# Kernel optimization log

Hardware: AMD Instinct MI355X
Metric: run time of the kernel (lower is better)

## Reference

```python
"""Hybrid decoder trunk: 4 pre-RMSNorm residual layers, each with one parallel-head-group token-mixing
sub-layer (forgetting attention | causal Conformer convolution module | HGRN2 gated linear recurrence)
and a dense SwiGLU FFN, followed by a final RMSNorm.

Inputs:  x (BATCH, SEQ, D_MODEL) float32 plus per-layer parameters stacked on a leading DEPTH axis.
Output:  (BATCH, SEQ, D_MODEL).
"""
import jax, jax.numpy as jnp
from jax import lax

D_MODEL = 1024
BATCH = 4
SEQ = 8192
DEPTH = 4

HEAD_DIM = 64
ATT_HEADS = 6
D_ATT = ATT_HEADS * HEAD_DIM
D_CONV = 256
CONV_WIDTH = 31
HGRN_HEADS = 6
D_HGRN = HGRN_HEADS * HEAD_DIM
D_MIX = D_ATT + D_CONV + D_HGRN
D_FF = -(-8 * D_MODEL // (3 * 256)) * 256
Q_BLOCK = 128
CHUNK = 64
IN_SIZES = (D_ATT, D_ATT, D_ATT, ATT_HEADS, 2 * D_CONV, D_HGRN, D_HGRN, D_HGRN, D_HGRN)
D_IN = D_ATT * 3 + ATT_HEADS + 2 * D_CONV + D_HGRN * 4
RMS_EPS = 1e-6
LN_EPS = 1e-5


def _split_points():
    pts, acc = [], 0
    for s in IN_SIZES[:-1]:
        acc += s
        pts.append(acc)
    return pts


def _rmsnorm(x, g):
    xf = x.astype(jnp.float32)
    y = xf * lax.rsqrt(jnp.mean(xf * xf, axis=-1, keepdims=True) + RMS_EPS)
    return (y * g.astype(jnp.float32)).astype(x.dtype)


def _layernorm(x, g, b):
    xf = x.astype(jnp.float32)
    mu = jnp.mean(xf, axis=-1, keepdims=True)
    xc = xf - mu
    var = jnp.mean(xc * xc, axis=-1, keepdims=True)
    y = xc * lax.rsqrt(var + LN_EPS)
    return (y * g.astype(jnp.float32) + b.astype(jnp.float32)).astype(x.dtype)


def _heads(t, n):
    B, T, _ = t.shape
    return t.reshape(B, T, n, -1).transpose(0, 2, 1, 3)


def _merge(t):
    B, H, T, Dh = t.shape
    return t.transpose(0, 2, 1, 3).reshape(B, T, H * Dh)


def forgetting_attention(q, k, v, log_f):
    """FoX: softmax(q.k/sqrt(d) + c_t - c_s) with c = cumsum(log f), causal, 128-query blocks.
    q, k, v: (B, H, T, Dh); log_f: (B, H, T) float32."""
    B, H, T, Dh = q.shape
    nb = T // Q_BLOCK
    c = jnp.cumsum(log_f.astype(jnp.float32), axis=-1)
    qb = q.reshape(B, H, nb, Q_BLOCK, Dh).transpose(2, 0, 1, 3, 4)
    cb = c.reshape(B, H, nb, Q_BLOCK).transpose(2, 0, 1, 3)
    kpos = jnp.arange(T)
    scale = HEAD_DIM ** -0.5

    def one_block(args):
        i, q_i, c_i = args
        s = jnp.einsum('bhqd,bhkd->bhqk', q_i, k).astype(jnp.float32) * scale
        s = s + (c_i[..., :, None] - c[..., None, :])
        qpos = i * Q_BLOCK + jnp.arange(Q_BLOCK)
        causal = kpos[None, :] <= qpos[:, None]
        s = jnp.where(causal, s, -jnp.inf)
        p = jax.nn.softmax(s, axis=-1).astype(v.dtype)
        return jnp.einsum('bhqk,bhkd->bhqd', p, v)

    o = lax.map(one_block, (jnp.arange(nb), qb, cb))
    return o.transpose(1, 2, 0, 3, 4).reshape(B, H, T, Dh)


def conformer_conv(u, conv_w, conv_b, ln_g, ln_b):
    """Causal Conformer convolution module body: GLU -> depthwise conv (width 31, left-padded)
    -> LayerNorm over channels -> swish. u: (B, T, 2*D_CONV) pointwise-projected input.
    The closing pointwise projection is this group's block of the shared output projection."""
    a, gate = jnp.split(u, 2, axis=-1)
    h = a * jax.nn.sigmoid(gate)
    h = lax.conv_general_dilated(
        h, conv_w[:, None, :], window_strides=(1,), padding=[(CONV_WIDTH - 1, 0)],
        dimension_numbers=('NWC', 'WIO', 'NWC'), feature_group_count=D_CONV) + conv_b
    h = _layernorm(h, ln_g, ln_b)
    return jax.nn.silu(h)


def hgrn2_recurrence(q, k, v, log_f):
    """S_t = diag(f_t) S_{t-1} + k_t^T v_t,  o_t = q_t S_t, chunkwise (intra-chunk pairwise decays,
    inter-chunk state carried by lax.scan). q, k, log_f: (B, H, T, Dk); v: (B, H, T, Dv); float32."""
    B, H, T, Dk = q.shape
    Dv = v.shape[-1]
    nc = T // CHUNK

    def to_chunks(t):
        return t.reshape(B, H, nc, CHUNK, t.shape[-1]).transpose(2, 0, 1, 3, 4)

    tri = jnp.tril(jnp.ones((CHUNK, CHUNK), dtype=bool))

    def step(S, inp):
        q_c, k_c, v_c, g_c = inp
        b = jnp.cumsum(g_c, axis=-2)
        diff = b[..., :, None, :] - b[..., None, :, :]
        decay = jnp.exp(jnp.where(tri[:, :, None], diff, -jnp.inf))
        a = jnp.einsum('bhtd,bhtsd,bhsd->bhts', q_c, decay, k_c)
        o = (jnp.einsum('bhts,bhsv->bhtv', a, v_c)
             + jnp.einsum('bhtd,bhdv->bhtv', q_c * jnp.exp(b), S))
        b_end = b[..., -1:, :]
        S = (jnp.exp(b_end[..., 0, :])[..., None] * S
             + jnp.einsum('bhsd,bhsv->bhdv', k_c * jnp.exp(b_end - b), v_c))
        return S, o

    S0 = jnp.zeros((B, H, Dk, Dv), jnp.float32)
    _, o = lax.scan(step, S0, (to_chunks(q), to_chunks(k), to_chunks(v), to_chunks(log_f)))
    return o.transpose(1, 2, 0, 3, 4).reshape(B, H, T, Dv)


def setup_inputs(seed: int = 0) -> dict:
    key = jax.random.key(seed)
    ks = jax.random.split(key, 16)
    f32 = jnp.float32

    def nrm(k, shape, scale):
        return jax.random.normal(k, shape, f32) * scale

    res_scale = (2 * DEPTH) ** -0.5
    return {
        "x": nrm(ks[0], (BATCH, SEQ, D_MODEL), 1.0),
        "norm_mix_g": 1.0 + nrm(ks[1], (DEPTH, D_MODEL), 0.02),
        "w_in": nrm(ks[2], (DEPTH, D_MODEL, D_IN), D_MODEL ** -0.5),
        "fgate_b": 2.0 + nrm(ks[3], (DEPTH, ATT_HEADS), 0.1),
        "conv_w": nrm(ks[4], (DEPTH, CONV_WIDTH, D_CONV), CONV_WIDTH ** -0.5),
        "conv_b": nrm(ks[5], (DEPTH, D_CONV), 0.02),
        "conv_ln_g": 1.0 + nrm(ks[6], (DEPTH, D_CONV), 0.02),
        "conv_ln_b": nrm(ks[7], (DEPTH, D_CONV), 0.02),
        "hgrn_lb_logits": nrm(ks[8], (DEPTH, D_HGRN), 0.5),
        "hgrn_norm_g": 1.0 + nrm(ks[9], (DEPTH, HEAD_DIM), 0.02),
        "w_out": nrm(ks[10], (DEPTH, D_MIX, D_MODEL), D_MIX ** -0.5 * res_scale),
        "norm_ffn_g": 1.0 + nrm(ks[11], (DEPTH, D_MODEL), 0.02),
        "w_ffn_in": nrm(ks[12], (DEPTH, D_MODEL, 2 * D_FF), D_MODEL ** -0.5),
        "w_ffn_out": nrm(ks[13], (DEPTH, D_FF, D_MODEL), D_FF ** -0.5 * res_scale),
        "norm_final_g": 1.0 + nrm(ks[14], (D_MODEL,), 0.02),
    }


def reference(x, norm_mix_g, w_in, fgate_b, conv_w, conv_b, conv_ln_g, conv_ln_b,
              hgrn_lb_logits, hgrn_norm_g, w_out, norm_ffn_g, w_ffn_in, w_ffn_out, norm_final_g):
    f32 = jnp.float32
    lb_all = jnp.cumsum(jax.nn.softmax(hgrn_lb_logits.astype(f32), axis=0), axis=0)
    lb_all = lb_all - lb_all[0:1]
    split_pts = _split_points()

    for l in range(DEPTH):
        h = _rmsnorm(x, norm_mix_g[l])
        z = h @ w_in[l]
        q_a, k_a, v_a, f_a, c_in, q_h, f_h, i_h, g_h = jnp.split(z, split_pts, axis=-1)

        log_fa = jax.nn.log_sigmoid(f_a.astype(f32) + fgate_b[l].astype(f32)).transpose(0, 2, 1)
        att = _merge(forgetting_attention(_heads(q_a, ATT_HEADS), _heads(k_a, ATT_HEADS),
                                          _heads(v_a, ATT_HEADS), log_fa))

        cnv = conformer_conv(c_in, conv_w[l], conv_b[l], conv_ln_g[l], conv_ln_b[l])

        lb = lb_all[l]
        f = lb + (1.0 - lb) * jax.nn.sigmoid(f_h.astype(f32))
        o_h = hgrn2_recurrence(_heads(q_h.astype(f32), HGRN_HEADS), _heads(1.0 - f, HGRN_HEADS),
                               _heads(i_h.astype(f32), HGRN_HEADS), _heads(jnp.log(f), HGRN_HEADS))
        o_h = _rmsnorm(o_h, hgrn_norm_g[l])
        hg = _merge(o_h).astype(x.dtype) * jax.nn.silu(g_h)

        mix = jnp.concatenate([att.astype(x.dtype), cnv.astype(x.dtype), hg], axis=-1) @ w_out[l]
        x = x + mix

        h = _rmsnorm(x, norm_ffn_g[l])
        gate, up = jnp.split(h @ w_ffn_in[l], 2, axis=-1)
        x = x + (jax.nn.silu(gate) * up) @ w_ffn_out[l]

    return _rmsnorm(x, norm_final_g)
```

## Files before the change

kernel.hip:

```cpp
#include <hip/hip_runtime.h>
#include <hip/hip_cooperative_groups.h>
#include <cstdio>
#include <cstdint>
namespace cg = cooperative_groups;
__device__ __forceinline__ int opaque_tid() { int t = threadIdx.x; asm volatile("" : "+v"(t)); return t; }
namespace pg8 {
#define PG8_LAS __attribute__((address_space(3)))
typedef unsigned short bf16_t;
typedef short bf16x8 __attribute__((ext_vector_type(8)));
typedef float f32x4 __attribute__((ext_vector_type(4)));
typedef unsigned u32x4 __attribute__((ext_vector_type(4)));
constexpr int BM = 256, BK = 64, HALF = 128, HTB = HALF * BK * 2  , STAGE_BYTES = 8 * HTB, NXCD = 8, WGM = 8;

__host__ __device__ __forceinline__ int lds_byte(int r, int c) { const int st = (r >> 4) * 2 + (c >> 5), rr = r & 15, cc = c & 31, ob = rr * 64 + cc * 2; return st * 1024 + (ob ^ (((ob >> 9) & 1) << 5)); }
__host__ __device__ __forceinline__ void stage_rc(int b, int& R, int& C) { const int st = b / 1024, sb = b % 1024, swz = sb ^ (((sb >> 9) & 1) << 5); R = (st >> 1) * 16 + swz / 64; C = (st & 1) * 32 + (swz % 64) / 2; }
__host__ __device__ __forceinline__ int perm32(int rho) { const int n = rho >> 4, i = rho & 15; return 8 * (i >> 2) + 4 * n + (i & 3); }

struct Unit { int pm, pn; };
struct Gemm { const bf16_t* A; const bf16_t* Bt; int M, N, K; };

struct StaticOrder {
    int nM, nN, nwg, G, c;
    __host__ __device__ void init(int M, int N, int G_, int c_) { nM = M / BM; nN = N / BM; nwg = nM * nN; G = G_; c = c_; }
    __host__ __device__ bool next(int i, Unit& u) const {
// ... 134 lines not shown
typedef float f32x4 __attribute__((ext_vector_type(4)));
typedef float f32x16 __attribute__((ext_vector_type(16)));
typedef unsigned u32x4 __attribute__((ext_vector_type(4)));
typedef unsigned u32x2 __attribute__((ext_vector_type(2)));
typedef float f32x2_t __attribute__((ext_vector_type(2)));
typedef __bf16 bf16x2_t __attribute__((ext_vector_type(2)));

constexpr int NBATCH = 4, T = 8192, D = 1024, DEPTH = 4, M = NBATCH * T;
constexpr int DIN = 3206, NIN = 3328, DFF = 2816, NFF = 5632;
constexpr int ZP = 2816, ZFP = 512;
constexpr int Z_QA = 0, Z_KA = 384, Z_VA = 768, Z_CV = 1152, Z_QH = 1664, Z_IH = 2048, Z_GH = 2432;
constexpr int ZF_FH = 0, ZF_FA = 384;
constexpr int MIX_ATT = 0, MIX_CNV = 384, MIX_HG = 640;
constexpr float LOG2E = 1.4426950408889634f;
constexpr float QSCALE = 0.125f * LOG2E;
constexpr int NHITEM = NBATCH * 6 * 128;
constexpr size_t MiB = 1u << 20;
constexpr size_t WS_WIN = 1 * MiB, WS_WOUT = 27 * MiB, WS_WFI = 35 * MiB, WS_WFO = 79 * MiB, WS_Z = 101 * MiB, WS_ZF = 277 * MiB, WS_XB = 341 * MiB,
                 WS_MIX = 405 * MiB, WS_KT = 469 * MiB, WS_SSQ = 493 * MiB, WS_CS = 495 * MiB, WS_KPM = 496 * MiB, WS_EM = 497 * MiB, WS_EE = 498 * MiB, WS_END = 499 * MiB;
constexpr int LDS_BYTES = 135168;

struct Args {
    const float *x, *norm_mix_g, *w_in, *fgate_b, *conv_w, *conv_b, *conv_ln_g, *conv_ln_b, *lb_logits, *hgrn_norm_g, *w_out, *norm_ffn_g, *w_ffn_in, *w_ffn_out, *norm_final_g;
    float* out; unsigned char* ws;
};

__device__ __forceinline__ unsigned cvtpk(float lo, float hi) { f32x2_t v = {lo, hi}; bf16x2_t b = __builtin_convertvector(v, bf16x2_t); return __builtin_bit_cast(unsigned, b); }
__device__ __forceinline__ float bf2f(unsigned short u) { return __uint_as_float((unsigned)u << 16); }
__device__ __forceinline__ float bflo(unsigned u) { return __uint_as_float(u << 16); }
__device__ __forceinline__ float bfhi(unsigned u) { return __uint_as_float(u & 0xffff0000u); }
__device__ __forceinline__ unsigned short f2bf(float f) { return (unsigned short)(cvtpk(f, 0.f) & 0xffffu); }
__device__ __forceinline__ float fast_rcp(float x) { return __builtin_amdgcn_rcpf(x); }
__device__ __forceinline__ float sigmoidf_(float x) { return fast_rcp(1.f + __expf(-x)); }
__device__ __forceinline__ float siluf_(float x) { return x * fast_rcp(1.f + __expf(-x)); }
__device__ __forceinline__ int crow(int r, int hi) { return (r & 3) + 8 * (r >> 2) + 4 * hi; }
__device__ __forceinline__ s16x4 trread(const LAS unsigned char* p) { typedef short v4i16_t __attribute__((ext_vector_type(4))); return __builtin_bit_cast(s16x4, __builtin_amdgcn_ds_read_tr16_b64_v4i16((LAS v4i16_t*)p)); }
__device__ __forceinline__ bf16x8 cat8(s16x4 lo, s16x4 hi) { return (bf16x8){lo[0], lo[1], lo[2], lo[3], hi[0], hi[1], hi[2], hi[3]}; }
__device__ __forceinline__ float wave_sum(float v) {
#pragma unroll
    for (int o = 1; o < 64; o <<= 1) v += __shfl_xor(v, o);
    return v;
}

__device__ __forceinline__ float row_rstd(const float* ssq, int row, int fq) {
    const f32x4 p = *(const f32x4*)(ssq + (size_t)row * 16 + 4 * fq);
    float s = (p[0] + p[1]) + (p[2] + p[3]); s += __shfl_xor(s, 16); s += __shfl_xor(s, 32);
    return rsqrtf(s * (1.0f / D) + 1e-6f);
}
struct EpiIn {
    static constexpr bool PERM = true, AFTER_DRAIN = false;
    bf16_t* Z; float* ZF; const float* ssq;
    __device__ __forceinline__ void operator()(const pg8::f32x4 (&acc)[2][2][4][2], const pg8::Unit& u, int wr, int wc, int fr, int fq) const {
        const int row0 = u.pm * 256 + wr * 64 + fr, col0 = u.pn * 256 + wc * 32 + 8 * fq;
#pragma unroll
        for (int ai = 0; ai < 2; ++ai)
#pragma unroll
            for (int m = 0; m < 4; ++m) {
                const int row = row0 + ai * 128 + m * 16; const float rs = row_rstd(ssq, row, fq);
#pragma unroll
                for (int bj = 0; bj < 2; ++bj) {
                    const f32x4 v0 = acc[ai][bj][m][0] * rs, v1 = acc[ai][bj][m][1] * rs; const int c = col0 + bj * 128;
                    if (u.pn < 11) { u32x4 w; w.x = cvtpk(v0[0], v0[1]); w.y = cvtpk(v0[2], v0[3]); w.z = cvtpk(v1[0], v1[1]); w.w = cvtpk(v1[2], v1[3]); *(u32x4*)(Z + (size_t)row * ZP + c) = w; }
                    else { float* p = ZF + (size_t)row * ZFP + (c - 2816); *(f32x4*)p = v0; *(f32x4*)(p + 4) = v1; }
                }
            }
    }
};
struct EpiRes {
    static constexpr bool PERM = true, AFTER_DRAIN = false;
    const float* base; float* out; bf16_t* xb; float* ssq;
    __device__ __forceinline__ void operator()(const pg8::f32x4 (&acc)[2][2][4][2], const pg8::Unit& u, int wr, int wc, int fr, int fq) const {
        const int row0 = u.pm * 256 + wr * 64 + fr, col0 = u.pn * 256 + wc * 32 + 8 * fq;
#pragma unroll
        for (int ai = 0; ai < 2; ++ai)
#pragma unroll
            for (int m = 0; m < 4; ++m) {
                const int row = row0 + ai * 128 + m * 16; float q = 0.f;
#pragma unroll
                for (int bj = 0; bj < 2; ++bj) {
                    const size_t off = (size_t)row * D + col0 + bj * 128;
                    const f32x4 v0 = acc[ai][bj][m][0] + *(const f32x4*)(base + off), v1 = acc[ai][bj][m][1] + *(const f32x4*)(base + off + 4);
                    *(f32x4*)(out + off) = v0; *(f32x4*)(out + off + 4) = v1;
                    u32x4 w; w.x = cvtpk(v0[0], v0[1]); w.y = cvtpk(v0[2], v0[3]); w.z = cvtpk(v1[0], v1[1]); w.w = cvtpk(v1[2], v1[3]); *(u32x4*)(xb + off) = w;
                    q += (v0[0] * v0[0] + v0[1] * v0[1]) + (v0[2] * v0[2] + v0[3] * v0[3]) + (v1[0] * v1[0] + v1[1] * v1[1]) + (v1[2] * v1[2] + v1[3] * v1[3]);
                }
                q += __shfl_xor(q, 16); q += __shfl_xor(q, 32);
                if (fq == 0) ssq[(size_t)row * 16 + u.pn * 4 + wc] = q;
            }
    }
};
struct EpiGlu {
    static constexpr bool PERM = true, AFTER_DRAIN = false;
    bf16_t* H; const float* ssq;
    __device__ __forceinline__ void operator()(const pg8::f32x4 (&acc)[2][2][4][2], const pg8::Unit& u, int wr, int wc, int fr, int fq) const {
        const int row0 = u.pm * 256 + wr * 64 + fr, col0 = u.pn * 128 + wc * 32 + 8 * fq;
#pragma unroll
        for (int ai = 0; ai < 2; ++ai)
#pragma unroll
            for (int m = 0; m < 4; ++m) {
                const int row = row0 + ai * 128 + m * 16; const float rs = row_rstd(ssq, row, fq);
                float hv[8];
#pragma unroll
                for (int n = 0; n < 2; ++n)
#pragma unroll
                    for (int e = 0; e < 4; ++e) { const float g = acc[ai][0][m][n][e] * rs, up = acc[ai][1][m][n][e] * rs; hv[n * 4 + e] = siluf_(g) * up; }
                u32x4 w; w.x = cvtpk(hv[0], hv[1]); w.y = cvtpk(hv[2], hv[3]); w.z = cvtpk(hv[4], hv[5]); w.w = cvtpk(hv[6], hv[7]);
                *(u32x4*)(H + (size_t)row * DFF + col0) = w;
            }
    }
};
__device__ __forceinline__ int map_win(int n) {
    if (n < 1152) return n;
    if (n < 1158) return 3200 + (n - 1152);
    if (n < 1670) return Z_CV + (n - 1158);
    if (n < 2054) return Z_QH + (n - 1670);
    if (n < 2438) return 2816 + (n - 2054);
    if (n < 2822) return Z_IH + (n - 2438);
    return Z_GH + (n - 2822);
}
template <int MODE>
__device__ __forceinline__ void transpose_item(const float* W, int K, int N, bf16_t* WT, const float* gs, LAS float* scr, int item, int lane) {
    const int nblk = (N + 31) / 32, kb = item / nblk, nb = item % nblk, k0 = 64 * kb, n0 = 32 * nb;
    const int nn = n0 + (lane & 31);
#pragma unroll 8
    for (int i = 0; i < 32; ++i) { const int kk = 2 * i + (lane >> 5); float v = (nn < N) ? W[(size_t)(k0 + kk) * N + nn] : 0.f; if (gs) v *= gs[k0 + kk]; scr[kk * 33 + (lane & 31)] = v; }
    asm volatile("s_waitcnt lgkmcnt(0)" ::: "memory");
    const int c = lane & 7;
#pragma unroll
    for (int j = 0; j < 4; ++j) {
        const int nl = (lane >> 3) + 8 * j, n = n0 + nl; const LAS float* s = scr + (8 * c) * 33 + nl;
        if (n < N) {
            int row; float sc = 1.f;
            if (MODE == 0) { row = map_win(n); if (n < 384) sc = QSCALE; }
            else if (MODE == 2) { row = (n < DFF) ? ((n >> 7) * 256 + (n & 127)) : ((((n - DFF) >> 7) * 256) + 128 + ((n - DFF) & 127)); }
            else row = n;
            u32x4 o; o.x = cvtpk(s[0 * 33] * sc, s[1 * 33] * sc); o.y = cvtpk(s[2 * 33] * sc, s[3 * 33] * sc); o.z = cvtpk(s[4 * 33] * sc, s[5 * 33] * sc); o.w = cvtpk(s[6 * 33] * sc, s[7 * 33] * sc);
            *(u32x4*)(WT + (size_t)row * K + k0 + 8 * c) = o;
        }
    }
    asm volatile("s_waitcnt lgkmcnt(0)" ::: "memory");
}
__device__ __forceinline__ void prologue(const Args& a, LAS unsigned char* lds, int G, int bx) {
    const int tid = opaque_tid(), lane = tid & 63, wid = __builtin_amdgcn_readfirstlane(tid >> 6), gw = bx * 8 + wid, NGW = G * 8;
    LAS float* scr = (LAS float*)(lds + wid * 16384);
    constexpr int I_IN = 16 * 101, I_OUT = 16 * 32, I_FI = 16 * 176, I_FO = 44 * 32, I_L = I_IN + I_OUT + I_FI + I_FO;
    for (int it = gw; it < DEPTH * I_L; it += NGW) {
        const int l = it / I_L; int r = it % I_L;
        if (r < I_IN) { transpose_item<0>(a.w_in + (size_t)l * D * DIN, D, DIN, (bf16_t*)(a.ws + WS_WIN) + (size_t)l * NIN * D, a.norm_mix_g + l * D, scr, r, lane); continue; } r -= I_IN;
        if (r < I_OUT) { transpose_item<1>(a.w_out + (size_t)l * D * D, D, D, (bf16_t*)(a.ws + WS_WOUT) + (size_t)l * D * D, nullptr, scr, r, lane); continue; } r -= I_OUT;
        if (r < I_FI) { transpose_item<2>(a.w_ffn_in + (size_t)l * D * NFF, D, NFF, (bf16_t*)(a.ws + WS_WFI) + (size_t)l * NFF * D, a.norm_ffn_g + l * D, scr, r, lane); continue; } r -= I_FI;
        transpose_item<1>(a.w_ffn_out + (size_t)l * DFF * D, DFF, D, (bf16_t*)(a.ws + WS_WFO) + (size_t)l * D * DFF, nullptr, scr, r, lane);
    }
    bf16_t* xb = (bf16_t*)(a.ws + WS_XB); float* ssq = (float*)(a.ws + WS_SSQ);
    for (int m = gw; m < M; m += NGW) {
        const f32x4* xr = (const f32x4*)(a.x + (size_t)m * D) + lane; float s = 0.f;
        u32x2* o8 = (u32x2*)(xb + (size_t)m * D) + lane;
#pragma unroll
        for (int j = 0; j < 4; ++j) { const f32x4 v = xr[64 * j]; s += (v[0] * v[0] + v[1] * v[1]) + (v[2] * v[2] + v[3] * v[3]); u32x2 w; w.x = cvtpk(v[0], v[1]); w.y = cvtpk(v[2], v[3]); o8[64 * j] = w; }
        s = wave_sum(s);
        if (lane < 16) ssq[(size_t)m * 16 + lane] = (lane == 0) ? s : 0.f;
    }
}
__device__ __forceinline__ void final_norm(const Args& a, int G, int bx) {
    const int tid = opaque_tid(), lane = tid & 63, wid = __builtin_amdgcn_readfirstlane(tid >> 6), gw = bx * 8 + wid, NGW = G * 8;
    for (int m = gw; m < M; m += NGW) {
        f32x4* xr = (f32x4*)(a.out + (size_t)m * D) + lane; const f32x4* gr = (const f32x4*)a.norm_final_g + lane;
        f32x4 v[4]; float s = 0.f;
#pragma unroll
        for (int j = 0; j < 4; ++j) { v[j] = xr[64 * j]; s += (v[j][0] * v[j][0] + v[j][1] * v[j][1]) + (v[j][2] * v[j][2] + v[j][3] * v[j][3]); }
        const float rs = rsqrtf(wave_sum(s) * (1.f / D) + 1e-6f);
#pragma unroll
        for (int j = 0; j < 4; ++j) xr[64 * j] = v[j] * rs * gr[64 * j];
    }
}

__device__ __forceinline__ void attn_prep(LAS unsigned char* L, const bf16_t* Z, const float* ZF, const float* fgb, float* cs, float* kpm, int bh) {
    const int tid = opaque_tid(), lane = tid & 63, wid = tid >> 6, b = bh / 6, h = bh % 6;
    LAS float* wtot = (LAS float*)L;
    LAS float* tm = (LAS float*)(L + 64);
    LAS float* tl = (LAS float*)(L + 64 + 2048);
    const float fb = fgb[h];
    float lf[16]; float s = 0.f;
    const size_t r0 = (size_t)b * T + 16 * tid;
#pragma unroll
    for (int i = 0; i < 16; ++i) { const float x = ZF[(r0 + i) * ZFP + ZF_FA + h] + fb; lf[i] = fminf(x, 0.f) - log1pf(__expf(-fabsf(x))); s += lf[i]; }
    float inc = s;
#pragma unroll
    for (int o = 1; o < 64; o <<= 1) { const float t = __shfl_up(inc, o); if (lane >= o) inc += t; }
    if (lane == 63) wtot[wid] = inc;
// ... 69 lines not shown
            float mx = fmaxf(p0[0], p1[0]);
#pragma unroll
            for (int r = 1; r < 16; ++r) mx = fmaxf(mx, fmaxf(p0[r], p1[r]));
            mx = fmaxf(mx, __shfl_xor(mx, 32));
            const float mnew = fmaxf(m, mx), alpha = __builtin_amdgcn_exp2f(m - mnew);
            float sum = 0.f;
#pragma unroll
            for (int r = 0; r < 16; ++r) { p0[r] = __builtin_amdgcn_exp2f(p0[r] - mnew); p1[r] = __builtin_amdgcn_exp2f(p1[r] - mnew); sum += p0[r] + p1[r]; }
            l = l * alpha + sum; m = mnew;
#pragma unroll
            for (int r = 0; r < 16; ++r) { o[0][r] *= alpha; o[1][r] *= alpha; }
            u32x4 pw[4];
#pragma unroll
            for (int e = 0; e < 4; ++e) { pw[0][e] = cvtpk(p0[2 * e], p0[2 * e + 1]); pw[1][e] = cvtpk(p0[8 + 2 * e], p0[9 + 2 * e]); pw[2][e] = cvtpk(p1[2 * e], p1[2 * e + 1]); pw[3][e] = cvtpk(p1[8 + 2 * e], p1[9 + 2 * e]); }
#pragma unroll
            for (int dh = 0; dh < 2; ++dh)
#pragma unroll
                for (int s = 0; s < 4; ++s) {
                    const LAS unsigned char* ap = Vb + (16 * s + 4 * hi + tq) * AV_STR + (32 * dh + 16 * tg1 + 4 * tp) * 2;
                    const bf16x8 vf = cat8(trread(ap), trread(ap + 8 * AV_STR));
                    o[dh] = __builtin_amdgcn_mfma_f32_32x32x16_bf16(vf, __builtin_bit_cast(bf16x8, pw[s]), o[dh], 0, 0, 0);
                }
        }
        if (more) {
            const int nb = buf ^ 1;
            *(LAS u32x4*)(L + nb * AK_BYTES + srow * AK_STR + sch * 16) = kreg; *(LAS u32x4*)(L + A_VOFF + nb * AV_BYTES + srow * AV_STR + sch * 16) = vreg;
            if (tid < 64) ((LAS float*)(L + A_BOFF + nb * 256))[tid] = (cref - cval) * LOG2E;
            const float kmax = sqrtf(kpm[bh * 128 + j - 1]) * 1.001f, bmax = (cref - csb[64 * (j - 1) + 63]) * LOG2E;
            const int vote = __all((qn * kmax + bmax - m) < -170.f);
            if (lane == 0) ((LAS int*)(L + A_VOTE + nb * 32))[wid] = vote;
        }
        __syncthreads();
        if (!more) break;
        { const LAS int* vp = (const LAS int*)(L + A_VOTE + (buf ^ 1) * 32); int all = 1;
#pragma unroll
          for (int w = 0; w < 8; ++w) all &= vp[w];
          if (all) break; }
        --j; buf ^= 1;
    }
    l += __shfl_xor(l, 32);
    const float inv = 1.0f / l;
    bf16_t* Op = MIX + (rowbase + t0 + r32) * D + MIX_ATT + h * 64;
#pragma unroll
    for (int dh = 0; dh < 2; ++dh)
#pragma unroll
        for (int g = 0; g < 4; ++g) { u32x2 w; w.x = cvtpk(o[dh][4 * g] * inv, o[dh][4 * g + 1] * inv); w.y = cvtpk(o[dh][4 * g + 2] * inv, o[dh][4 * g + 3] * inv); *(u32x2*)(Op + 32 * dh + 8 * g + 4 * hi) = w; }
    __syncthreads();
}

__device__ __forceinline__ void conv_item(LAS unsigned char* L, const bf16_t* Z, const float* cw, const float* cb, const float* lg, const float* lb, bf16_t* MIX, int item) {
    const int tid = opaque_tid(), lane = tid & 63, wid = tid >> 6; const int b = item >> 8, t0 = (item & 255) * 32; const size_t rowbase = (size_t)b * T;
    LAS float* hs = (LAS float*)L;
    LAS float* ob = (LAS float*)(L + 62 * 1024);
    for (int ci = tid; ci < 62 * 32; ci += 512) {
        const int r = ci >> 5, ch = ci & 31, t = t0 - 30 + r; f32x4 h0 = {0.f, 0.f, 0.f, 0.f}, h1 = h0;
        if (t >= 0) { const bf16_t* p = Z + (rowbase + t) * ZP + Z_CV + ch * 8; const u32x4 av = *(const u32x4*)p, gv = *(const u32x4*)(p + 256);
#pragma unroll
            for (int e = 0; e < 2; ++e) { h0[2 * e] = bflo(av[e]) * sigmoidf_(bflo(gv[e])); h0[2 * e + 1] = bfhi(av[e]) * sigmoidf_(bfhi(gv[e])); h1[2 * e] = bflo(av[2 + e]) * sigmoidf_(bflo(gv[2 + e])); h1[2 * e + 1] = bfhi(av[2 + e]) * sigmoidf_(bfhi(gv[2 + e])); } }
        *(LAS f32x4*)(hs + r * 256 + ch * 8) = h0; *(LAS f32x4*)(hs + r * 256 + ch * 8 + 4) = h1;
    }
    __syncthreads();
    { const int c = tid & 255, half = tid >> 8; float w[31];
#pragma unroll
      for (int jj = 0; jj < 31; ++jj) w[jj] = cw[jj * 256 + c];
      const float bias = cb[c];
      for (int tt = 0; tt < 16; ++tt) { const int tl = 16 * half + tt; float acc = bias;
#pragma unroll
          for (int jj = 0; jj < 31; ++jj) acc += w[jj] * hs[(tl + jj) * 256 + c];
          ob[tl * 256 + c] = acc; } }
    __syncthreads();
    { const f32x4 g4 = *(const f32x4*)(lg + 4 * lane), b4 = *(const f32x4*)(lb + 4 * lane);
#pragma unroll
      for (int k = 0; k < 4; ++k) { const int tl = 4 * wid + k; const f32x4 v = *(const LAS f32x4*)(ob + tl * 256 + 4 * lane);
          const float mu = wave_sum((v[0] + v[1]) + (v[2] + v[3])) * (1.f / 256.f); const f32x4 d = v - mu;
          const float var = wave_sum((d[0] * d[0] + d[1] * d[1]) + (d[2] * d[2] + d[3] * d[3])) * (1.f / 256.f); const float rs = rsqrtf(var + 1e-5f);
          const f32x4 y = d * rs * g4 + b4; u32x2 w; w.x = cvtpk(siluf_(y[0]), siluf_(y[1])); w.y = cvtpk(siluf_(y[2]), siluf_(y[3]));
          *(u32x2*)(MIX + (rowbase + t0 + tl) * D + MIX_CNV + 4 * lane) = w; } }
    __syncthreads();
}
__device__ __forceinline__ void hgrn_load_v(LAS unsigned char* vimg, const bf16_t* Z, size_t R0, int hh, int lane) {
#pragma unroll
    for (int it = 0; it < 8; ++it) { const int idx = it * 64 + lane, row = idx >> 3, ch = idx & 7; *(LAS u32x4*)(vimg + row * 128 + ch * 16) = *(const u32x4*)(Z + (R0 + row) * ZP + Z_IH + hh * 64 + ch * 8); }
}
__device__ __forceinline__ void hgrn_elem(float z, float lb, float oml, float& kk, float& g) {
    const float ez = __expf(-fabsf(z)), r = fast_rcp(1.f + ez), sp = r, sn = ez * r;
    const float sg = z >= 0.f ? sp : sn, oms = z >= 0.f ? sn : sp;
    const float f = fmaxf(lb + oml * sg, 1e-30f); kk = oml * oms; g = __logf(f);
}
__device__ __forceinline__ void hgrn_a(LAS unsigned char* Lw, const bf16_t* Z, bf16_t* MIX, const float* ZF, bf16_t* KT, const float* lbl, int layer, float* UT, float* EM, float* EE, int item, int lane) {
    const int c = item & 127, bhh = item >> 7, hh = bhh % 6, b = bhh / 6;
    const size_t R0 = (size_t)b * T + 64 * c; const int col = hh * 64 + lane;
    float lb;
    { float lg[4], mx = -1e30f;
#pragma unroll
      for (int i = 0; i < 4; ++i) { lg[i] = lbl[i * 384 + col]; mx = fmaxf(mx, lg[i]); }
      float se = 0.f, num = 0.f;
#pragma unroll
      for (int i = 0; i < 4; ++i) { const float e = __expf(lg[i] - mx); se += e; if (i >= 1 && i <= layer) num += e; }
      lb = num / se; }
    const float oml = 1.f - lb;
    LAS unsigned char* kimg = Lw; LAS unsigned char* vimg = Lw + 8192;
    hgrn_load_v(vimg, Z, R0, hh, lane);
    float nb = 0.f;
#pragma unroll 1
    for (int bt = 0; bt < 2; ++bt) {
        const int base = 16 - 16 * bt; float zv[16]; unsigned short qv[16];
#pragma unroll
        for (int i = 0; i < 16; ++i) { zv[i] = ZF[(R0 + base + i) * ZFP + ZF_FH + col]; qv[i] = Z[(R0 + base + i) * ZP + Z_QH + col]; }
#pragma unroll
        for (int i = 15; i >= 0; --i) { const int t = base + i; float kk, g; hgrn_elem(zv[i], lb, oml, kk, g);
            const unsigned short qt = f2bf(bf2f(qv[i]) * __expf(-nb)), kt = f2bf(kk * __expf(nb));
            MIX[(R0 + t) * D + MIX_HG + col] = qt; KT[(R0 + t) * 384 + col] = kt; *(LAS unsigned short*)(kimg + t * 128 + lane * 2) = kt; nb += g; }
    }
    float fa = 0.f;
#pragma unroll 1
    for (int bt = 0; bt < 2; ++bt) {
        const int base = 32 + 16 * bt; float zv[16]; unsigned short qv[16];
#pragma unroll
        for (int i = 0; i < 16; ++i) { zv[i] = ZF[(R0 + base + i) * ZFP + ZF_FH + col]; qv[i] = Z[(R0 + base + i) * ZP + Z_QH + col]; }
#pragma unroll
        for (int i = 0; i < 16; ++i) { const int t = base + i; float kk, g; hgrn_elem(zv[i], lb, oml, kk, g); fa += g;
            const unsigned short qt = f2bf(bf2f(qv[i]) * __expf(fa)), kt = f2bf(kk * __expf(-fa));
            MIX[(R0 + t) * D + MIX_HG + col] = qt; KT[(R0 + t) * 384 + col] = kt; *(LAS unsigned short*)(kimg + t * 128 + lane * 2) = kt; }
    }
    EM[(size_t)item * 64 + lane] = __expf(nb); EE[(size_t)item * 64 + lane] = __expf(nb + fa);
    const float usc = __expf(fa);
    asm volatile("s_waitcnt lgkmcnt(0)" ::: "memory");
    const int tq = (lane & 15) >> 2, tp = lane & 3, tg1 = (lane >> 4) & 1, hi = lane >> 5, r32 = lane & 31;
#pragma unroll
    for (int vh = 0; vh < 2; ++vh)
#pragma unroll
        for (int dh = 0; dh < 2; ++dh) {
            f32x16 acc = f32x16{};
#pragma unroll
            for (int st = 0; st < 4; ++st) {
                const LAS unsigned char* ap = vimg + (16 * st + 8 * hi + tq) * 128 + (32 * vh + 16 * tg1 + 4 * tp) * 2;
                const LAS unsigned char* bp = kimg + (16 * st + 8 * hi + tq) * 128 + (32 * dh + 16 * tg1 + 4 * tp) * 2;
                acc = __builtin_amdgcn_mfma_f32_32x32x16_bf16(cat8(trread(ap), trread(ap + 4 * 128)), cat8(trread(bp), trread(bp + 4 * 128)), acc, 0, 0, 0);
            }
            const float sc = __shfl(usc, 32 * dh + r32);
#pragma unroll
            for (int r = 0; r < 16; ++r) UT[(size_t)item * 4096 + (32 * vh + crow(r, hi)) * 64 + 32 * dh + r32] = acc[r] * sc;
        }
    asm volatile("s_waitcnt lgkmcnt(0)" ::: "memory");
}
__device__ __forceinline__ void hgrn_scan(const float* UT, const float* EM, const float* EE, bf16_t* SP, int item) {
    const int bhh = item >> 3, seg = item & 7, e = seg * 512 + opaque_tid(), dk = e & 63;
    float S = 0.f;
#pragma unroll 1
    for (int c0 = 0; c0 < 128; c0 += 8) {
        float u[8], em[8], ee[8];
#pragma unroll
        for (int i = 0; i < 8; ++i) { const size_t it = (size_t)bhh * 128 + c0 + i; u[i] = UT[it * 4096 + e]; em[i] = EM[it * 64 + dk]; ee[i] = EE[it * 64 + dk]; }
#pragma unroll
        for (int i = 0; i < 8; ++i) { const size_t it = (size_t)bhh * 128 + c0 + i; SP[it * 4096 + e] = f2bf(em[i] * S); S = ee[i] * S + u[i]; }
    }
}
__device__ __forceinline__ void hgrn_o(LAS unsigned char* Lw, const bf16_t* Z, const bf16_t* KT, const bf16_t* SP, const float* ng, bf16_t* MIX, int item, int lane) {
    const int c = item & 127, bhh = item >> 7, hh = bhh % 6, b = bhh / 6;
    const size_t R0 = (size_t)b * T + 64 * c;
    const int tq = (lane & 15) >> 2, tp = lane & 3, tg1 = (lane >> 4) & 1, hi = lane >> 5, r32 = lane & 31;
    LAS unsigned char* vimg = Lw;
    hgrn_load_v(vimg, Z, R0, hh, lane);
    asm volatile("s_waitcnt lgkmcnt(0)" ::: "memory");
#pragma unroll 1
    for (int tau = 0; tau < 2; ++tau) {
        bf16x8 qf[4];
        { const bf16_t* qp = MIX + (R0 + 32 * tau + r32) * D + MIX_HG + hh * 64 + 8 * hi;
#pragma unroll
          for (int st = 0; st < 4; ++st) qf[st] = *(const bf16x8*)(qp + 16 * st); }
        f32x16 X[2];
#pragma unroll
        for (int sh = 0; sh < 2; ++sh) { X[sh] = f32x16{}; const bf16_t* kp = KT + (R0 + 32 * sh + r32) * 384 + hh * 64 + 8 * hi;
#pragma unroll
            for (int st = 0; st < 4; ++st) X[sh] = __builtin_amdgcn_mfma_f32_32x32x16_bf16(*(const bf16x8*)(kp + 16 * st), qf[st], X[sh], 0, 0, 0); }
        const int t = 32 * tau + r32;
#pragma unroll
        for (int sh = 0; sh < 2; ++sh)
#pragma unroll
            for (int r = 0; r < 16; ++r) if (32 * sh + crow(r, hi) > t) X[sh][r] = 0.f;
        u32x4 pw[4];
#pragma unroll
        for (int e = 0; e < 4; ++e) { pw[0][e] = cvtpk(X[0][2 * e], X[0][2 * e + 1]); pw[1][e] = cvtpk(X[0][8 + 2 * e], X[0][9 + 2 * e]); pw[2][e] = cvtpk(X[1][2 * e], X[1][2 * e + 1]); pw[3][e] = cvtpk(X[1][8 + 2 * e], X[1][9 + 2 * e]); }
        f32x16 Y[2];
#pragma unroll
        for (int vh = 0; vh < 2; ++vh) { Y[vh] = f32x16{};
#pragma unroll
            for (int st = 0; st < 4; ++st) { const LAS unsigned char* ap = vimg + (16 * st + 4 * hi + tq) * 128 + (32 * vh + 16 * tg1 + 4 * tp) * 2;
                Y[vh] = __builtin_amdgcn_mfma_f32_32x32x16_bf16(cat8(trread(ap), trread(ap + 8 * 128)), __builtin_bit_cast(bf16x8, pw[st]), Y[vh], 0, 0, 0); }
            const bf16_t* sp = SP + ((size_t)item * 64 + 32 * vh + r32) * 64 + 8 * hi;
#pragma unroll
            for (int ds = 0; ds < 4; ++ds) Y[vh] = __builtin_amdgcn_mfma_f32_32x32x16_bf16(*(const bf16x8*)(sp + 16 * ds), qf[ds], Y[vh], 0, 0, 0); }
        float ss = 0.f;
#pragma unroll
        for (int r = 0; r < 16; ++r) ss += Y[0][r] * Y[0][r] + Y[1][r] * Y[1][r];
        ss += __shfl_xor(ss, 32);
        const float rs = rsqrtf(ss * (1.f / 64.f) + 1e-6f);
        const size_t R = R0 + t;
#pragma unroll
        for (int vh = 0; vh < 2; ++vh)
#pragma unroll
            for (int g4 = 0; g4 < 4; ++g4) { const int v0 = 32 * vh + 8 * g4 + 4 * hi;
                const u32x2 gw = *(const u32x2*)(Z + R * ZP + Z_GH + hh * 64 + v0); const f32x4 n4 = *(const f32x4*)(ng + v0);
                const float y0 = Y[vh][4 * g4] * rs * n4[0] * siluf_(bflo(gw.x)), y1 = Y[vh][4 * g4 + 1] * rs * n4[1] * siluf_(bfhi(gw.x));
                const float y2 = Y[vh][4 * g4 + 2] * rs * n4[2] * siluf_(bflo(gw.y)), y3 = Y[vh][4 * g4 + 3] * rs * n4[3] * siluf_(bfhi(gw.y));
                u32x2 w; w.x = cvtpk(y0, y1); w.y = cvtpk(y2, y3); *(u32x2*)(MIX + R * D + MIX_HG + hh * 64 + v0) = w; }
    }
    asm volatile("s_waitcnt lgkmcnt(0)" ::: "memory");
// ... 17 lines not shown
struct XcdBarrier {
    unsigned* bar; unsigned x;
    volatile LAS unsigned* st;
};

__device__ __forceinline__ XcdBarrier xcd_barrier_post(unsigned* bar, volatile LAS unsigned* st) {
    XcdBarrier b; b.bar = bar; b.x = xb_xcc_id(); b.st = st;
    if (threadIdx.x == 0) (void)xb_add(&bar[XB_XCNT(b.x)], 1u);
    return b;
}
__device__ __forceinline__ void xcd_barrier_complete(unsigned* bar, unsigned x, unsigned& nloc, unsigned& nx) {
    const unsigned G = gridDim.x * gridDim.y * gridDim.z;
    unsigned sum, cnt, mine, sp = 0u;
    for (;;) {
        sum = 0u; cnt = 0u; mine = 0u;
#pragma unroll
        for (unsigned j = 0; j < 16; ++j) { const unsigned c = xb_ld(&bar[XB_XCNT(j)]); sum += c; cnt += (c > 0u) ? 1u : 0u; mine = (j == x) ? c : mine; }
        if (sum == G) break;
        __builtin_amdgcn_s_sleep(1);
        if ((++sp & 255u) == 0u) { if (xb_ld(&bar[XB_TMO])) break; if (sp > XB_SPIN_CAP) { atomicAdd(&bar[XB_TMO], 1u); break; } }
    }
    nloc = mine > 0u ? mine : 1u; nx = cnt > 0u ? cnt : 1u;
}

__device__ __forceinline__ void xcd_barrier(const XcdBarrier& b) {
    asm volatile("s_waitcnt vmcnt(0)" ::: "memory");
    __syncthreads();
    if (threadIdx.x == 0) {
        unsigned* bar = b.bar;
        __builtin_amdgcn_s_waitcnt(0);
        unsigned nloc = b.st[0], nx = b.st[1];
        if (nloc == 0u) { xcd_barrier_complete(bar, b.x, nloc, nx); b.st[0] = nloc; b.st[1] = nx; }
        const unsigned old = xb_add(&bar[XB_XSUB(b.x)], 1u);
        const unsigned gen = old / nloc;
        if (old + 1u == (gen + 1u) * nloc) {
            __builtin_amdgcn_fence(__ATOMIC_RELEASE, "agent");
            asm volatile("s_waitcnt vmcnt(0)" ::: "memory");
            const unsigned og = xb_add(&bar[XB_TOP], 1u);
            const unsigned tg = og / nx;
            if (og + 1u == (tg + 1u) * nx) xb_add(&bar[XB_TOPGEN], 1u);
            else XB_SPIN(xb_ld(&bar[XB_TOPGEN]) == tg, bar);
            __builtin_amdgcn_fence(__ATOMIC_ACQUIRE, "agent");
            xb_add(&bar[XB_XGEN(b.x)], 1u);
            asm volatile("s_waitcnt vmcnt(0)" ::: "memory");
        } else {
            XB_SPIN(xb_ld(&bar[XB_XGEN(b.x)]) == gen, bar);
            __builtin_amdgcn_fence(__ATOMIC_ACQUIRE, "agent");
            asm volatile("s_waitcnt vmcnt(0)" ::: "memory");
        }
    }
    __syncthreads();
}

#ifndef REP_A
#define REP_A 1
#endif
#ifndef REP_C
#define REP_C 1
#endif
#ifndef REP_D
#define REP_D 1
#endif
#ifndef REP_F
#define REP_F 1
#endif
#ifndef REP_B
#define REP_B 1
#endif
#ifndef XSYNC
#define XSYNC 0
#endif
__global__ void __launch_bounds__(512, 2) fwd_megakernel(Args a) {
    extern __shared__ __attribute__((aligned(16))) unsigned char lds_raw[];
    cg::grid_group grid = cg::this_grid();
    LAS unsigned char* lds = (LAS unsigned char*)lds_raw;
    const int G = gridDim.x, bx = blockIdx.x;
    volatile LAS unsigned* MISC = (volatile LAS unsigned*)(lds + LDS_BYTES - 64);
    if (threadIdx.x < 16) MISC[threadIdx.x] = 0u;
    if (bx == 0) for (int u = threadIdx.x; u < XCD_BAR_WORDS; u += 512) ((unsigned*)a.ws)[u] = 0u;
    unsigned char* ws = a.ws;
    bf16_t* win_t = (bf16_t*)(ws + WS_WIN); bf16_t* wout_t = (bf16_t*)(ws + WS_WOUT); bf16_t* wfi_t = (bf16_t*)(ws + WS_WFI); bf16_t* wfo_t = (bf16_t*)(ws + WS_WFO);
    bf16_t* Z = (bf16_t*)(ws + WS_Z); bf16_t* H = Z; float* ZF = (float*)(ws + WS_ZF); bf16_t* SP = (bf16_t*)(ws + WS_ZF);
    bf16_t* XB = (bf16_t*)(ws + WS_XB); float* UT = (float*)(ws + WS_XB); bf16_t* MIX = (bf16_t*)(ws + WS_MIX); bf16_t* KT = (bf16_t*)(ws + WS_KT);
    float* SSQ = (float*)(ws + WS_SSQ); float* CS = (float*)(ws + WS_CS); float* KPM = (float*)(ws + WS_KPM); float* EM = (float*)(ws + WS_EM); float* EE = (float*)(ws + WS_EE);

#ifndef SKIP_P
    prologue(a, lds, G, bx);
#endif
    grid.sync();
    const XcdBarrier xbar = xcd_barrier_post((unsigned*)a.ws, MISC);
#define GSYNC() xcd_barrier(xbar)
#pragma unroll 1
    for (int l = 0; l < DEPTH; ++l) {
#ifndef SKIP_A
        for (int rep = 0; rep < REP_A; ++rep)
        { pg8::Gemm g{XB, win_t + (size_t)l * NIN * D, M, NIN, D}; pg8::StaticOrder S; S.init(M, NIN, G, bx); EpiIn E{Z, ZF, SSQ};
          pg8::gemm_phase<EpiIn, pg8::StaticOrder, true, true>(lds, g, S, E); }
#endif
        GSYNC();
#ifndef SKIP_B
        for (int rep = 0; rep < REP_B; ++rep) {
        for (int it = bx; it < 24 + 1024; it += G) {
            if (it < 24) attn_prep(lds, Z, ZF, a.fgate_b + l * 6, CS, KPM, it);
            else conv_item(lds, Z, a.conv_w + (size_t)l * 31 * 256, a.conv_b + l * 256, a.conv_ln_g + l * 256, a.conv_ln_b + l * 256, MIX, it - 24);
        }
        __syncthreads();
        { const int tid = opaque_tid(), lane = tid & 63, wid = __builtin_amdgcn_readfirstlane(tid >> 6);
          for (int it = bx * 8 + wid; it < NHITEM; it += G * 8) hgrn_a(lds + wid * 16384, Z, MIX, ZF, KT, a.lb_logits, l, UT, EM, EE, it, lane); }
        __syncthreads(); }
#endif
        GSYNC();
#ifndef SKIP_C
        for (int rep = 0; rep < REP_C; ++rep) {
        for (int it = bx; it < 192; it += G) hgrn_scan(UT, EM, EE, SP, it);
        for (int i = 0;; ++i) {
            const int pos = i * G + ((i & 1) ? (G - 1 - bx) : bx); if (pos >= 768) break;
            attn_unit(lds, Z, CS, KPM, MIX, pos % 24, 31 - pos / 24);
        }
        }
        for (int xs = 0; xs < XSYNC; ++xs) GSYNC();
#endif
        GSYNC();
#ifndef SKIP_D
        for (int rep = 0; rep < REP_D; ++rep)
        { const int tid = opaque_tid(), lane = tid & 63, wid = __builtin_amdgcn_readfirstlane(tid >> 6);
          for (int it = bx * 8 + wid; it < NHITEM; it += G * 8) hgrn_o(lds + wid * 16384, Z, KT, SP, a.hgrn_norm_g + l * 64, MIX, it, lane); }
#endif
        GSYNC();
#ifndef SKIP_E
        { pg8::Gemm g{MIX, wout_t + (size_t)l * D * D, M, D, D}; pg8::StaticOrder S; S.init(M, D, G, bx); EpiRes E{l == 0 ? a.x : a.out, a.out, XB, SSQ};
          pg8::gemm_phase<EpiRes, pg8::StaticOrder, true, true>(lds, g, S, E); }
#endif
        GSYNC();
#ifndef SKIP_F
        for (int rep = 0; rep < REP_F; ++rep)
        { pg8::Gemm g{XB, wfi_t + (size_t)l * NFF * D, M, NFF, D}; pg8::StaticOrder S; S.init(M, NFF, G, bx); EpiGlu E{H, SSQ};
          pg8::gemm_phase<EpiGlu, pg8::StaticOrder, true, true>(lds, g, S, E); }
#endif
        GSYNC();
#ifndef SKIP_G
        { pg8::Gemm g{H, wfo_t + (size_t)l * D * DFF, M, D, DFF}; pg8::StaticOrder S; S.init(M, D, G, bx); EpiRes E{a.out, a.out, XB, SSQ};
          pg8::gemm_phase<EpiRes, pg8::StaticOrder, true, true>(lds, g, S, E); }
#endif
        GSYNC();
    }
#ifndef SKIP_N
    final_norm(a, G, bx);
#endif
}

extern "C" void kernel_launch(void* const* d_in, const int* in_sizes, int n_in, void* d_out, int out_size, void* d_ws, size_t ws_size, hipStream_t stream) {
    static int grid = 0;
    if (grid == 0) {
        if (n_in != 15 || out_size != M * D || ws_size < WS_END) { fprintf(stderr, "kernel_launch: unexpected problem (n_in %d out %d ws %zu)\n", n_in, out_size, ws_size); grid = -1; return; }
        int dev = 0, cus = 0, per = 0;
        hipGetDevice(&dev); hipDeviceGetAttribute(&cus, hipDeviceAttributeMultiprocessorCount, dev);
        hipFuncSetAttribute((const void*)fwd_megakernel, hipFuncAttributeMaxDynamicSharedMemorySize, LDS_BYTES);
        if (hipOccupancyMaxActiveBlocksPerMultiprocessor(&per, (const void*)fwd_megakernel, 512, LDS_BYTES) != hipSuccess || per < 1) { fprintf(stderr, "kernel_launch: occupancy query gave %d\n", per); per = 1; }
        (void)hipGetLastError();
        grid = cus * per;
        fprintf(stderr, "kernel_launch: grid %d (cus %d x %d), ws %zu\n", grid, cus, per, ws_size);
    }
    if (grid < 0) return;
    Args a{};
    a.x = (const float*)d_in[0]; a.norm_mix_g = (const float*)d_in[1]; a.w_in = (const float*)d_in[2]; a.fgate_b = (const float*)d_in[3]; a.conv_w = (const float*)d_in[4];
    a.conv_b = (const float*)d_in[5]; a.conv_ln_g = (const float*)d_in[6]; a.conv_ln_b = (const float*)d_in[7]; a.lb_logits = (const float*)d_in[8]; a.hgrn_norm_g = (const float*)d_in[9];
    a.w_out = (const float*)d_in[10]; a.norm_ffn_g = (const float*)d_in[11]; a.w_ffn_in = (const float*)d_in[12]; a.w_ffn_out = (const float*)d_in[13]; a.norm_final_g = (const float*)d_in[14];
    a.out = (float*)d_out; a.ws = (unsigned char*)d_ws;
    void* args[] = {&a};
    hipError_t e = hipLaunchCooperativeKernel((const void*)fwd_megakernel, dim3(grid), dim3(512), args, LDS_BYTES, stream);
    if (e != hipSuccess) fprintf(stderr, "kernel_launch: cooperative launch failed: %s (grid %d)\n", hipGetErrorString(e), grid);
}
```

Before: 5.682 ms.

## Dynamic attention work queue, hoisted epilogue loads, register-tiled conv and batched scans

Replaces the static serpentine assignment of attention units with a dynamic atomic work counter, so blocks that finish early take the remaining causal units. It also hoists row-rstd and residual loads ahead of the stores in the GEMM epilogues, batches loads in the weight transpose and conv staging, keeps the conv input window in registers, and deepens the HGRN scan batch from 8 to 16. The aim is better load balance across blocks and more memory-level parallelism. The cost is one atomic plus a block barrier per attention unit, and higher register pressure from the larger register arrays.

```diff
diff --git a/kernel.hip b/kernel.hip
--- a/kernel.hip
+++ b/kernel.hip
@@ -210,11 +210,17 @@
     bf16_t* Z; float* ZF; const float* ssq;
     __device__ __forceinline__ void operator()(const pg8::f32x4 (&acc)[2][2][4][2], const pg8::Unit& u, int wr, int wc, int fr, int fq) const {
         const int row0 = u.pm * 256 + wr * 64 + fr, col0 = u.pn * 256 + wc * 32 + 8 * fq;
+        float rsv[2][4];
 #pragma unroll
         for (int ai = 0; ai < 2; ++ai)
 #pragma unroll
+            for (int m = 0; m < 4; ++m) rsv[ai][m] = row_rstd(ssq, row0 + ai * 128 + m * 16, fq);
+        asm volatile("" ::: "memory");
+#pragma unroll
+        for (int ai = 0; ai < 2; ++ai)
+#pragma unroll
             for (int m = 0; m < 4; ++m) {
-                const int row = row0 + ai * 128 + m * 16; const float rs = row_rstd(ssq, row, fq);
+                const int row = row0 + ai * 128 + m * 16; const float rs = rsv[ai][m];
 #pragma unroll
                 for (int bj = 0; bj < 2; ++bj) {
                     const f32x4 v0 = acc[ai][bj][m][0] * rs, v1 = acc[ai][bj][m][1] * rs; const int c = col0 + bj * 128;
@@ -230,14 +236,20 @@
     __device__ __forceinline__ void operator()(const pg8::f32x4 (&acc)[2][2][4][2], const pg8::Unit& u, int wr, int wc, int fr, int fq) const {
         const int row0 = u.pm * 256 + wr * 64 + fr, col0 = u.pn * 256 + wc * 32 + 8 * fq;
 #pragma unroll
-        for (int ai = 0; ai < 2; ++ai)
+        for (int ai = 0; ai < 2; ++ai) {
+            f32x4 bv[4][2][2];
+#pragma unroll
+            for (int m = 0; m < 4; ++m)
+#pragma unroll
+                for (int bj = 0; bj < 2; ++bj) { const size_t off = (size_t)(row0 + ai * 128 + m * 16) * D + col0 + bj * 128; bv[m][bj][0] = *(const f32x4*)(base + off); bv[m][bj][1] = *(const f32x4*)(base + off + 4); }
+            asm volatile("" ::: "memory");
 #pragma unroll
             for (int m = 0; m < 4; ++m) {
                 const int row = row0 + ai * 128 + m * 16; float q = 0.f;
 #pragma unroll
                 for (int bj = 0; bj < 2; ++bj) {
                     const size_t off = (size_t)row * D + col0 + bj * 128;
-                    const f32x4 v0 = acc[ai][bj][m][0] + *(const f32x4*)(base + off), v1 = acc[ai][bj][m][1] + *(const f32x4*)(base + off + 4);
+                    const f32x4 v0 = acc[ai][bj][m][0] + bv[m][bj][0], v1 = acc[ai][bj][m][1] + bv[m][bj][1];
                     *(f32x4*)(out + off) = v0; *(f32x4*)(out + off + 4) = v1;
                     u32x4 w; w.x = cvtpk(v0[0], v0[1]); w.y = cvtpk(v0[2], v0[3]); w.z = cvtpk(v1[0], v1[1]); w.w = cvtpk(v1[2], v1[3]); *(u32x4*)(xb + off) = w;
                     q += (v0[0] * v0[0] + v0[1] * v0[1]) + (v0[2] * v0[2] + v0[3] * v0[3]) + (v1[0] * v1[0] + v1[1] * v1[1]) + (v1[2] * v1[2] + v1[3] * v1[3]);
@@ -245,6 +257,8 @@
                 q += __shfl_xor(q, 16); q += __shfl_xor(q, 32);
                 if (fq == 0) ssq[(size_t)row * 16 + u.pn * 4 + wc] = q;
             }
+            asm volatile("" ::: "memory");
+        }
     }
 };
 struct EpiGlu {
@@ -252,11 +266,17 @@
     bf16_t* H; const float* ssq;
     __device__ __forceinline__ void operator()(const pg8::f32x4 (&acc)[2][2][4][2], const pg8::Unit& u, int wr, int wc, int fr, int fq) const {
         const int row0 = u.pm * 256 + wr * 64 + fr, col0 = u.pn * 128 + wc * 32 + 8 * fq;
+        float rsv[2][4];
 #pragma unroll
         for (int ai = 0; ai < 2; ++ai)
 #pragma unroll
+            for (int m = 0; m < 4; ++m) rsv[ai][m] = row_rstd(ssq, row0 + ai * 128 + m * 16, fq);
+        asm volatile("" ::: "memory");
+#pragma unroll
+        for (int ai = 0; ai < 2; ++ai)
+#pragma unroll
             for (int m = 0; m < 4; ++m) {
-                const int row = row0 + ai * 128 + m * 16; const float rs = row_rstd(ssq, row, fq);
+                const int row = row0 + ai * 128 + m * 16; const float rs = rsv[ai][m];
                 float hv[8];
 #pragma unroll
                 for (int n = 0; n < 2; ++n)
@@ -280,10 +300,15 @@
 __device__ __forceinline__ void transpose_item(const float* W, int K, int N, bf16_t* WT, const float* gs, LAS float* scr, int item, int lane) {
     const int nblk = (N + 31) / 32, kb = item / nblk, nb = item % nblk, k0 = 64 * kb, n0 = 32 * nb;
     const int nn = n0 + (lane & 31);
-#pragma unroll 8
-    for (int i = 0; i < 32; ++i) { const int kk = 2 * i + (lane >> 5); float v = (nn < N) ? W[(size_t)(k0 + kk) * N + nn] : 0.f; if (gs) v *= gs[k0 + kk]; scr[kk * 33 + (lane & 31)] = v; }
+    float tv[32];
+#pragma unroll
+    for (int i = 0; i < 32; ++i) { const int kk = 2 * i + (lane >> 5); tv[i] = (nn < N) ? W[(size_t)(k0 + kk) * N + nn] : 0.f; }
+    const int c = lane & 7;
+    f32x4 g0 = {1.f, 1.f, 1.f, 1.f}, g1 = g0;
+    if (gs) { g0 = *(const f32x4*)(gs + k0 + 8 * c); g1 = *(const f32x4*)(gs + k0 + 8 * c + 4); }
+#pragma unroll
+    for (int i = 0; i < 32; ++i) scr[(2 * i + (lane >> 5)) * 33 + (lane & 31)] = tv[i];
     asm volatile("s_waitcnt lgkmcnt(0)" ::: "memory");
-    const int c = lane & 7;
 #pragma unroll
     for (int j = 0; j < 4; ++j) {
         const int nl = (lane >> 3) + 8 * j, n = n0 + nl; const LAS float* s = scr + (8 * c) * 33 + nl;
@@ -292,7 +317,8 @@
             if (MODE == 0) { row = map_win(n); if (n < 384) sc = QSCALE; }
             else if (MODE == 2) { row = (n < DFF) ? ((n >> 7) * 256 + (n & 127)) : ((((n - DFF) >> 7) * 256) + 128 + ((n - DFF) & 127)); }
             else row = n;
-            u32x4 o; o.x = cvtpk(s[0 * 33] * sc, s[1 * 33] * sc); o.y = cvtpk(s[2 * 33] * sc, s[3 * 33] * sc); o.z = cvtpk(s[4 * 33] * sc, s[5 * 33] * sc); o.w = cvtpk(s[6 * 33] * sc, s[7 * 33] * sc);
+            u32x4 o; o.x = cvtpk(s[0 * 33] * (sc * g0[0]), s[1 * 33] * (sc * g0[1])); o.y = cvtpk(s[2 * 33] * (sc * g0[2]), s[3 * 33] * (sc * g0[3]));
+            o.z = cvtpk(s[4 * 33] * (sc * g1[0]), s[5 * 33] * (sc * g1[1])); o.w = cvtpk(s[6 * 33] * (sc * g1[2]), s[7 * 33] * (sc * g1[3]));
             *(u32x4*)(WT + (size_t)row * K + k0 + 8 * c) = o;
         }
     }
@@ -468,22 +494,27 @@
     const int tid = opaque_tid(), lane = tid & 63, wid = tid >> 6; const int b = item >> 8, t0 = (item & 255) * 32; const size_t rowbase = (size_t)b * T;
     LAS float* hs = (LAS float*)L;
     LAS float* ob = (LAS float*)(L + 62 * 1024);
-    for (int ci = tid; ci < 62 * 32; ci += 512) {
-        const int r = ci >> 5, ch = ci & 31, t = t0 - 30 + r; f32x4 h0 = {0.f, 0.f, 0.f, 0.f}, h1 = h0;
-        if (t >= 0) { const bf16_t* p = Z + (rowbase + t) * ZP + Z_CV + ch * 8; const u32x4 av = *(const u32x4*)p, gv = *(const u32x4*)(p + 256);
-#pragma unroll
-            for (int e = 0; e < 2; ++e) { h0[2 * e] = bflo(av[e]) * sigmoidf_(bflo(gv[e])); h0[2 * e + 1] = bfhi(av[e]) * sigmoidf_(bfhi(gv[e])); h1[2 * e] = bflo(av[2 + e]) * sigmoidf_(bflo(gv[2 + e])); h1[2 * e + 1] = bfhi(av[2 + e]) * sigmoidf_(bfhi(gv[2 + e])); } }
-        *(LAS f32x4*)(hs + r * 256 + ch * 8) = h0; *(LAS f32x4*)(hs + r * 256 + ch * 8 + 4) = h1;
-    }
-    __syncthreads();
-    { const int c = tid & 255, half = tid >> 8; float w[31];
+    { u32x4 av[4], gv[4];
+#pragma unroll
+      for (int k = 0; k < 4; ++k) { const int ci = tid + 512 * k, r = ci >> 5, ch = ci & 31, t = t0 - 30 + r; av[k] = (u32x4){0u, 0u, 0u, 0u}; gv[k] = av[k];
+          if (ci < 62 * 32 && t >= 0) { const bf16_t* p = Z + (rowbase + t) * ZP + Z_CV + ch * 8; av[k] = *(const u32x4*)p; gv[k] = *(const u32x4*)(p + 256); } }
+#pragma unroll
+      for (int k = 0; k < 4; ++k) { const int ci = tid + 512 * k, r = ci >> 5, ch = ci & 31; f32x4 h0, h1;
+#pragma unroll
+          for (int e = 0; e < 2; ++e) { h0[2 * e] = bflo(av[k][e]) * sigmoidf_(bflo(gv[k][e])); h0[2 * e + 1] = bfhi(av[k][e]) * sigmoidf_(bfhi(gv[k][e])); h1[2 * e] = bflo(av[k][2 + e]) * sigmoidf_(bflo(gv[k][2 + e])); h1[2 * e + 1] = bfhi(av[k][2 + e]) * sigmoidf_(bfhi(gv[k][2 + e])); }
+          if (ci < 62 * 32) { *(LAS f32x4*)(hs + r * 256 + ch * 8) = h0; *(LAS f32x4*)(hs + r * 256 + ch * 8 + 4) = h1; } } }
+    __syncthreads();
+    { const int c = tid & 255, half = tid >> 8; float w[31], hw[46];
 #pragma unroll
       for (int jj = 0; jj < 31; ++jj) w[jj] = cw[jj * 256 + c];
       const float bias = cb[c];
-      for (int tt = 0; tt < 16; ++tt) { const int tl = 16 * half + tt; float acc = bias;
-#pragma unroll
-          for (int jj = 0; jj < 31; ++jj) acc += w[jj] * hs[(tl + jj) * 256 + c];
-          ob[tl * 256 + c] = acc; } }
+#pragma unroll
+      for (int i = 0; i < 46; ++i) hw[i] = hs[(16 * half + i) * 256 + c];
+#pragma unroll
+      for (int tt = 0; tt < 16; ++tt) { float acc = bias;
+#pragma unroll
+          for (int jj = 0; jj < 31; ++jj) acc += w[jj] * hw[tt + jj];
+          ob[(16 * half + tt) * 256 + c] = acc; } }
     __syncthreads();
     { const f32x4 g4 = *(const f32x4*)(lg + 4 * lane), b4 = *(const f32x4*)(lb + 4 * lane);
 #pragma unroll
@@ -494,6 +525,7 @@
           *(u32x2*)(MIX + (rowbase + t0 + tl) * D + MIX_CNV + 4 * lane) = w; } }
     __syncthreads();
 }
+
 __device__ __forceinline__ void hgrn_load_v(LAS unsigned char* vimg, const bf16_t* Z, size_t R0, int hh, int lane) {
 #pragma unroll
     for (int it = 0; it < 8; ++it) { const int idx = it * 64 + lane, row = idx >> 3, ch = idx & 7; *(LAS u32x4*)(vimg + row * 128 + ch * 16) = *(const u32x4*)(Z + (R0 + row) * ZP + Z_IH + hh * 64 + ch * 8); }
@@ -564,12 +596,12 @@
     const int bhh = item >> 3, seg = item & 7, e = seg * 512 + opaque_tid(), dk = e & 63;
     float S = 0.f;
 #pragma unroll 1
-    for (int c0 = 0; c0 < 128; c0 += 8) {
-        float u[8], em[8], ee[8];
-#pragma unroll
-        for (int i = 0; i < 8; ++i) { const size_t it = (size_t)bhh * 128 + c0 + i; u[i] = UT[it * 4096 + e]; em[i] = EM[it * 64 + dk]; ee[i] = EE[it * 64 + dk]; }
-#pragma unroll
-        for (int i = 0; i < 8; ++i) { const size_t it = (size_t)bhh * 128 + c0 + i; SP[it * 4096 + e] = f2bf(em[i] * S); S = ee[i] * S + u[i]; }
+    for (int c0 = 0; c0 < 128; c0 += 16) {
+        float u[16], em[16], ee[16];
+#pragma unroll
+        for (int i = 0; i < 16; ++i) { const size_t it = (size_t)bhh * 128 + c0 + i; u[i] = UT[it * 4096 + e]; em[i] = EM[it * 64 + dk]; ee[i] = EE[it * 64 + dk]; }
+#pragma unroll
+        for (int i = 0; i < 16; ++i) { const size_t it = (size_t)bhh * 128 + c0 + i; SP[it * 4096 + e] = f2bf(em[i] * S); S = ee[i] * S + u[i]; }
     }
 }
 __device__ __forceinline__ void hgrn_o(LAS unsigned char* Lw, const bf16_t* Z, const bf16_t* KT, const bf16_t* SP, const float* ng, bf16_t* MIX, int item, int lane) {
@@ -693,6 +725,12 @@
     __syncthreads();
 }
 
+#ifndef REP_P
+#define REP_P 1
+#endif
+#ifndef REP_E
+#define REP_E 1
+#endif
 #ifndef REP_A
 #define REP_A 1
 #endif
@@ -718,7 +756,7 @@
     const int G = gridDim.x, bx = blockIdx.x;
     volatile LAS unsigned* MISC = (volatile LAS unsigned*)(lds + LDS_BYTES - 64);
     if (threadIdx.x < 16) MISC[threadIdx.x] = 0u;
-    if (bx == 0) for (int u = threadIdx.x; u < XCD_BAR_WORDS; u += 512) ((unsigned*)a.ws)[u] = 0u;
+    if (bx == 0) for (int u = threadIdx.x; u < 8192; u += 512) ((unsigned*)a.ws)[u] = 0u;
     unsigned char* ws = a.ws;
     bf16_t* win_t = (bf16_t*)(ws + WS_WIN); bf16_t* wout_t = (bf16_t*)(ws + WS_WOUT); bf16_t* wfi_t = (bf16_t*)(ws + WS_WFI); bf16_t* wfo_t = (bf16_t*)(ws + WS_WFO);
     bf16_t* Z = (bf16_t*)(ws + WS_Z); bf16_t* H = Z; float* ZF = (float*)(ws + WS_ZF); bf16_t* SP = (bf16_t*)(ws + WS_ZF);
@@ -726,7 +764,7 @@
     float* SSQ = (float*)(ws + WS_SSQ); float* CS = (float*)(ws + WS_CS); float* KPM = (float*)(ws + WS_KPM); float* EM = (float*)(ws + WS_EM); float* EE = (float*)(ws + WS_EE);
 
 #ifndef SKIP_P
-    prologue(a, lds, G, bx);
+    for (int rep = 0; rep < REP_P; ++rep) prologue(a, lds, G, bx);
 #endif
     grid.sync();
     const XcdBarrier xbar = xcd_barrier_post((unsigned*)a.ws, MISC);
@@ -754,10 +792,14 @@
 #ifndef SKIP_C
         for (int rep = 0; rep < REP_C; ++rep) {
         for (int it = bx; it < 192; it += G) hgrn_scan(UT, EM, EE, SP, it);
-        for (int i = 0;; ++i) {
-            const int pos = i * G + ((i & 1) ? (G - 1 - bx) : bx); if (pos >= 768) break;
+        for (;;) {
+            if (threadIdx.x == 0) MISC[4] = atomicAdd((unsigned*)a.ws + 4096 + 64 * (l * REP_C + rep), 1u);
+            __syncthreads();
+            const int pos = (int)MISC[4];
+            if (pos >= 768) break;
             attn_unit(lds, Z, CS, KPM, MIX, pos % 24, 31 - pos / 24);
         }
+        __syncthreads();
         }
         for (int xs = 0; xs < XSYNC; ++xs) GSYNC();
 #endif
@@ -769,6 +811,7 @@
 #endif
         GSYNC();
 #ifndef SKIP_E
+        for (int rep = 0; rep < ((l == 0) ? REP_E : 1); ++rep)
         { pg8::Gemm g{MIX, wout_t + (size_t)l * D * D, M, D, D}; pg8::StaticOrder S; S.init(M, D, G, bx); EpiRes E{l == 0 ? a.x : a.out, a.out, XB, SSQ};
           pg8::gemm_phase<EpiRes, pg8::StaticOrder, true, true>(lds, g, S, E); }
 #endif
```

Result: faster. 5.369 ms (-5.5%).
